# Kernel tuning notes

Hardware: AMD Instinct MI355X
Metric: run time of the kernel (lower is better)

## Reference

```python
"""Hybrid decoder trunk: 2 layers over a meta-token-prefixed sequence.

Inputs:
  x                : (BATCH, SEQ, D_MODEL) residual stream
  meta             : (N_META, D_MODEL) learned meta tokens, prepended before layer 0
  norm_mix_g       : (DEPTH, D_MODEL) pre-RMSNorm gains before each token mixer
  norm_mlp_g       : (DEPTH, D_MODEL) pre-RMSNorm gains before each channel mixer
  even_*           : params of even layers (retention + conformer conv head groups)
  odd_*            : params of odd layers (stick-breaking attention)
  mlp_w1, mlp_w2   : (DEPTH, D_MODEL, D_FF), (DEPTH, D_FF, D_MODEL) squared-ReLU MLP
Output: (BATCH, SEQ, D_MODEL) residual stream with meta positions dropped.
"""
import jax, jax.numpy as jnp
from jax import lax

D_MODEL = 1024
BATCH = 8
SEQ = 4096
DEPTH = 2

N_META = 16
CHUNK = 128
PAD_FRONT = (-N_META) % CHUNK
RET_HEADS = 4
RET_QK_DIM = D_MODEL // 8
RET_V_DIM = 2 * RET_QK_DIM
RET_QK_W = RET_HEADS * RET_QK_DIM
RET_V_W = RET_HEADS * RET_V_DIM
CONV_CH = D_MODEL
CONV_WIDTH = 31
MIX_IN_EVEN = 2 * RET_QK_W + 2 * RET_V_W + 2 * CONV_CH
MIX_OUT_EVEN = RET_V_W + CONV_CH
RET_DECAY_OFFSET = 5.0
ROPE_BASE = 10000.0
SB_HEADS = 16
SB_HEAD_DIM = D_MODEL // SB_HEADS
D_FF = 4 * D_MODEL
EPS = 1e-6
N_EVEN = (DEPTH + 1) // 2
N_ODD = DEPTH // 2


def rmsnorm(x, g):
    xf = x.astype(jnp.float32)
    y = xf * lax.rsqrt(jnp.mean(xf * xf, axis=-1, keepdims=True) + EPS) * g.astype(jnp.float32)
    return y.astype(x.dtype)


def layernorm(x, g, b):
    xf = x.astype(jnp.float32)
    mu = jnp.mean(xf, axis=-1, keepdims=True)
    var = jnp.mean(jnp.square(xf - mu), axis=-1, keepdims=True)
    y = (xf - mu) * lax.rsqrt(var + EPS) * g.astype(jnp.float32) + b.astype(jnp.float32)
    return y.astype(x.dtype)


def rotary(x):
    P, d = x.shape[1], x.shape[-1]
    half = d // 2
    inv_freq = ROPE_BASE ** (-jnp.arange(half, dtype=jnp.float32) / half)
    ang = jnp.arange(P, dtype=jnp.float32)[:, None] * inv_freq[None, :]
    cos = jnp.cos(ang)[None, :, None, :]
    sin = jnp.sin(ang)[None, :, None, :]
    x1, x2 = x[..., :half], x[..., half:]
    return jnp.concatenate([x1 * cos - x2 * sin, x1 * sin + x2 * cos], axis=-1)


def retention_chunkwise(q, k, v):
    b, P, H, dk = q.shape
    dv = v.shape[-1]
    n = P // CHUNK
    log_g = jnp.log1p(-jnp.exp2(-RET_DECAY_OFFSET - jnp.arange(H, dtype=jnp.float32)))
    idx = jnp.arange(CHUNK, dtype=jnp.float32)
    diff = idx[:, None] - idx[None, :]
    inner_decay = jnp.where(diff[None] >= 0, jnp.exp(jnp.maximum(diff, 0.0)[None] * log_g[:, None, None]), 0.0)
    qc = q.reshape(b, n, CHUNK, H, dk)
    kc = k.reshape(b, n, CHUNK, H, dk)
    vc = v.reshape(b, n, CHUNK, H, dv)
    scores = jnp.einsum('bnihd,bnjhd->bnhij', qc, kc) * inner_decay
    o_inner = jnp.einsum('bnhij,bnjhe->bnihe', scores, vc)
    k_dec = kc * jnp.exp((CHUNK - 1 - idx)[:, None] * log_g[None, :])[:, :, None]
    kv = jnp.einsum('bnjhd,bnjhe->nbhde', k_dec, vc)
    chunk_decay = jnp.exp(CHUNK * log_g)[None, :, None, None]

    def step(state, kv_n):
        return chunk_decay * state + kv_n, state

    _, prev = lax.scan(step, jnp.zeros((b, H, dk, dv), jnp.float32), kv)
    q_dec = qc * jnp.exp((idx + 1.0)[:, None] * log_g[None, :])[:, :, None]
    o_cross = jnp.einsum('bnihd,nbhde->bnihe', q_dec, prev)
    return (o_inner + o_cross).reshape(b, P, H, dv)


def head_groupnorm(o, g):
    mu = jnp.mean(o, axis=-1, keepdims=True)
    var = jnp.mean(jnp.square(o - mu), axis=-1, keepdims=True)
    return (o - mu) * lax.rsqrt(var + EPS) * g.astype(jnp.float32)


def conformer_conv(u, conv_w, conv_b, ln_g, ln_b):
    a, gate = jnp.split(u, 2, axis=-1)
    hdn = a * jax.nn.sigmoid(gate)
    y = lax.conv_general_dilated(
        hdn, conv_w[:, None, :].astype(hdn.dtype), window_strides=(1,),
        padding=[(CONV_WIDTH - 1, 0)], dimension_numbers=('NWC', 'WIO', 'NWC'),
        feature_group_count=CONV_CH)
    y = y + conv_b.astype(y.dtype)
    return jax.nn.silu(layernorm(y, ln_g, ln_b))


def even_mixer(h, w_in, gn_g, conv_w, conv_b, ln_g, ln_b, w_out):
    b, L, _ = h.shape
    proj = h @ w_in.astype(h.dtype)
    q, k, v, g, u = jnp.split(proj, [RET_QK_W, 2 * RET_QK_W, 2 * RET_QK_W + RET_V_W,
                                     2 * RET_QK_W + 2 * RET_V_W], axis=-1)
    pad = ((0, 0), (PAD_FRONT, 0), (0, 0), (0, 0))
    q = jnp.pad(q.astype(jnp.float32).reshape(b, L, RET_HEADS, RET_QK_DIM), pad)
    k = jnp.pad(k.astype(jnp.float32).reshape(b, L, RET_HEADS, RET_QK_DIM), pad)
    v = jnp.pad(v.astype(jnp.float32).reshape(b, L, RET_HEADS, RET_V_DIM), pad)
    q = rotary(q)
    k = rotary(k) * (RET_QK_DIM ** -0.5)
    o = retention_chunkwise(q, k, v)[:, PAD_FRONT:]
    o = head_groupnorm(o, gn_g).reshape(b, L, RET_V_W).astype(h.dtype)
    o = jax.nn.silu(g) * o
    c = conformer_conv(u, conv_w, conv_b, ln_g, ln_b)
    return jnp.concatenate([o, c], axis=-1) @ w_out.astype(h.dtype)


def stick_breaking(q, k, v, n_pad):
    b, H, P, d = q.shape
    n = P // CHUNK
    scale = d ** -0.5
    key_pos = jnp.arange(P)

    def block(i):
        qb = lax.dynamic_slice_in_dim(q, i * CHUNK, CHUNK, axis=2)
        z = jnp.einsum('bhqd,bhkd->bhqk', qb, k) * scale
        q_pos = i * CHUNK + jnp.arange(CHUNK)
        valid = (key_pos[None, :] < q_pos[:, None]) & (key_pos[None, :] >= n_pad)
        log_keep = jnp.where(valid, jax.nn.log_sigmoid(-z), 0.0)
        after = lax.cumsum(log_keep, axis=3, reverse=True) - log_keep
        w = jnp.where(valid, jnp.exp(jax.nn.log_sigmoid(z) + after), 0.0)
        return jnp.einsum('bhqk,bhkd->bhqd', w, v)

    out = lax.map(block, jnp.arange(n))
    return jnp.transpose(out, (1, 0, 3, 2, 4)).reshape(b, P, H, d)


def odd_mixer(h, w_qkv, qn_g, kn_g, w_o):
    b, L, _ = h.shape
    qkv = h @ w_qkv.astype(h.dtype)
    q, k, v = jnp.split(qkv, 3, axis=-1)
    q = rmsnorm(q.reshape(b, L, SB_HEADS, SB_HEAD_DIM), qn_g)
    k = rmsnorm(k.reshape(b, L, SB_HEADS, SB_HEAD_DIM), kn_g)
    v = v.reshape(b, L, SB_HEADS, SB_HEAD_DIM)
    pad = ((0, 0), (PAD_FRONT, 0), (0, 0), (0, 0))
    to_bhpd = lambda t: jnp.transpose(jnp.pad(t.astype(jnp.float32), pad), (0, 2, 1, 3))
    o = stick_breaking(to_bhpd(q), to_bhpd(k), to_bhpd(v), PAD_FRONT)[:, PAD_FRONT:]
    o = o.reshape(b, L, D_MODEL).astype(h.dtype)
    return o @ w_o.astype(h.dtype)


def sq_relu_mlp(h, w1, w2):
    return jnp.square(jax.nn.relu(h @ w1.astype(h.dtype))) @ w2.astype(h.dtype)


def setup_inputs(seed: int = 0) -> dict:
    key = jax.random.key(seed)
    ks = jax.random.split(key, 17)
    nrm = lambda kk, shape, s: jax.random.normal(kk, shape, jnp.float32) * s
    return {
        "x": nrm(ks[0], (BATCH, SEQ, D_MODEL), 1.0),
        "meta": nrm(ks[1], (N_META, D_MODEL), 1.0),
        "norm_mix_g": 1.0 + nrm(ks[2], (DEPTH, D_MODEL), 0.02),
        "norm_mlp_g": 1.0 + nrm(ks[3], (DEPTH, D_MODEL), 0.02),
        "even_w_in": nrm(ks[4], (N_EVEN, D_MODEL, MIX_IN_EVEN), D_MODEL ** -0.5),
        "even_ret_gn_g": 1.0 + nrm(ks[5], (N_EVEN, RET_HEADS, RET_V_DIM), 0.02),
        "even_conv_w": nrm(ks[6], (N_EVEN, CONV_WIDTH, CONV_CH), CONV_WIDTH ** -0.5),
        "even_conv_b": nrm(ks[7], (N_EVEN, CONV_CH), 0.01),
        "even_conv_ln_g": 1.0 + nrm(ks[8], (N_EVEN, CONV_CH), 0.02),
        "even_conv_ln_b": nrm(ks[9], (N_EVEN, CONV_CH), 0.01),
        "even_w_out": nrm(ks[10], (N_EVEN, MIX_OUT_EVEN, D_MODEL), MIX_OUT_EVEN ** -0.5),
        "odd_w_qkv": nrm(ks[11], (N_ODD, D_MODEL, 3 * D_MODEL), D_MODEL ** -0.5),
        "odd_q_norm_g": 1.0 + nrm(ks[12], (N_ODD, SB_HEAD_DIM), 0.02),
        "odd_k_norm_g": 1.0 + nrm(ks[13], (N_ODD, SB_HEAD_DIM), 0.02),
        "odd_w_o": nrm(ks[14], (N_ODD, D_MODEL, D_MODEL), D_MODEL ** -0.5),
        "mlp_w1": nrm(ks[15], (DEPTH, D_MODEL, D_FF), D_MODEL ** -0.5),
        "mlp_w2": nrm(ks[16], (DEPTH, D_FF, D_MODEL), D_FF ** -0.5),
    }


def reference(x, meta, norm_mix_g, norm_mlp_g, even_w_in, even_ret_gn_g, even_conv_w,
              even_conv_b, even_conv_ln_g, even_conv_ln_b, even_w_out, odd_w_qkv,
              odd_q_norm_g, odd_k_norm_g, odd_w_o, mlp_w1, mlp_w2):
    b = x.shape[0]
    meta_b = jnp.broadcast_to(meta[None].astype(x.dtype), (b, N_META, D_MODEL))
    h = jnp.concatenate([meta_b, x], axis=1)
    for layer in range(DEPTH):
        j = layer // 2
        hn = rmsnorm(h, norm_mix_g[layer])
        if layer % 2 == 0:
            mix = even_mixer(hn, even_w_in[j], even_ret_gn_g[j], even_conv_w[j], even_conv_b[j],
                             even_conv_ln_g[j], even_conv_ln_b[j], even_w_out[j])
        else:
            mix = odd_mixer(hn, odd_w_qkv[j], odd_q_norm_g[j], odd_k_norm_g[j], odd_w_o[j])
        h = h + mix
        h = h + sq_relu_mlp(rmsnorm(h, norm_mlp_g[layer]), mlp_w1[layer], mlp_w2[layer])
    return h[:, N_META:]
```

## Files before the change

### kernel.hip

```cpp
#include <hip/hip_runtime.h>
#include <hip/hip_cooperative_groups.h>
#include <cstdio>
#include <cstdint>
namespace cg = cooperative_groups;
__host__ __device__ __forceinline__ int rowbase(int pm) { return (pm >> 4) * 4224 + 128 + (pm & 15) * 256; }
namespace pg8 {
#define PG8_LAS __attribute__((address_space(3)))
typedef unsigned short bf16_t;
typedef short bf16x8 __attribute__((ext_vector_type(8)));
typedef float f32x4 __attribute__((ext_vector_type(4)));
typedef unsigned u32x4 __attribute__((ext_vector_type(4)));
constexpr int BM = 256, BK = 64, HALF = 128, HTB = HALF * BK * 2  , STAGE_BYTES = 8 * HTB, NXCD = 8, WGM = 8;

__host__ __device__ __forceinline__ int lds_byte(int r, int c) { const int st = (r >> 4) * 2 + (c >> 5), rr = r & 15, cc = c & 31, ob = rr * 64 + cc * 2; return st * 1024 + (ob ^ (((ob >> 9) & 1) << 5)); }
__host__ __device__ __forceinline__ void stage_rc(int b, int& R, int& C) { const int st = b / 1024, sb = b % 1024, swz = sb ^ (((sb >> 9) & 1) << 5); R = (st >> 1) * 16 + swz / 64; C = (st & 1) * 32 + (swz % 64) / 2; }
__host__ __device__ __forceinline__ int perm32(int rho) { const int n = rho >> 4, i = rho & 15; return 8 * (i >> 2) + 4 * n + (i & 3); }

struct Unit { int pm, pn; };
struct Gemm { const bf16_t* A; const bf16_t* Bt; int M, N, K; };

struct StaticOrder {
    int nM, nN, nwg, G, c;
    __host__ __device__ void init(int M, int N, int G_, int c_) { nM = M / BM; nN = N / BM; nwg = nM * nN; G = G_; c = c_; }
    __host__ __device__ bool next(int i, Unit& u) const {
// ... 144 lines not shown
constexpr size_t UNIT = (size_t)RP * 1024 * 2;
constexpr size_t WS_R0 = 0, WS_R1 = 2 * UNIT, WS_R2 = 3 * UNIT, WS_R3 = 4 * UNIT, WS_R4 = 5 * UNIT;
constexpr size_t WS_WIN = 6 * UNIT;
constexpr size_t WS_WOUT = WS_WIN + (size_t)5120 * 1024 * 2;
constexpr size_t WS_W1 = WS_WOUT + (size_t)1024 * 2048 * 2;
constexpr size_t WS_W2 = WS_W1 + 2 * (size_t)4096 * 1024 * 2;
constexpr size_t WS_WQKV = WS_W2 + 2 * (size_t)4096 * 1024 * 2;
constexpr size_t WS_WO = WS_WQKV + (size_t)3072 * 1024 * 2;
constexpr size_t WS_ROPE = WS_WO + (size_t)1024 * 1024 * 2;
constexpr size_t WS_SS = WS_ROPE + (size_t)PP * 64 * 8;
constexpr size_t SS_BYTES = (size_t)RP * 16 * 4;
constexpr size_t WS_METAH = WS_SS + 4 * SS_BYTES;
constexpr size_t WS_HM1 = WS_METAH;
constexpr size_t WS_HIDM = WS_HM1 + (size_t)16 * 1024 * 4;
constexpr size_t WS_HM2P = WS_HIDM + (size_t)16 * 4096 * 4;
constexpr size_t WS_END = WS_HM2P + (size_t)4 * 16 * 1024 * 4 + 16384;

__device__ __forceinline__ unsigned pk2(float a, float b) { f32x2 v = {a, b}; bf16x2v r = __builtin_convertvector(v, bf16x2v); return __builtin_bit_cast(unsigned, r); }
__device__ __forceinline__ float bf_lo(unsigned u) { return __uint_as_float(u << 16); }
__device__ __forceinline__ float bf_hi(unsigned u) { return __uint_as_float(u & 0xffff0000u); }
__device__ __forceinline__ float wave_sum(float v) {
#pragma unroll
    for (int o = 1; o < 64; o <<= 1) v += __shfl_xor(v, o);
    return v;
}
__device__ __forceinline__ float rs_of(const float* ssp, int row) {
    const f32x4* s = (const f32x4*)(ssp + (size_t)row * 16);
    const f32x4 a = (s[0] + s[1]) + (s[2] + s[3]);
    return rsqrtf(((a.x + a.y) + (a.z + a.w)) * (1.0f / 1024.0f) + 1e-6f);
}
__device__ __forceinline__ float lg2gamma(int h) { return h == 0 ? -0.04580368961312479f : h == 1 ? -0.02272007650008353f : h == 2 ? -0.011315313227834146f : -0.005646563141142063f; }
__device__ __forceinline__ float fexp2(float x) { return __builtin_amdgcn_exp2f(x); }
__device__ __forceinline__ float frcp(float x) { return __builtin_amdgcn_rcpf(x); }
__device__ __forceinline__ float sigmoidf_(float x) { return frcp(1.0f + fexp2(-1.4426950408889634f * x)); }
__device__ __forceinline__ int crow(int r, int h) { return (r & 3) + 8 * (r >> 2) + 4 * h; }
#define MFMA32(a, b, c) __builtin_amdgcn_mfma_f32_32x32x16_bf16((a), (b), (c), 0, 0, 0)
#define LDS_WAIT() asm volatile("s_waitcnt lgkmcnt(0)" ::: "memory")

__device__ __forceinline__ int l2p_in(int c) {
    if (c < 1024) { const int blk = c >> 9, cc = c & 511, head = cc >> 7, dd = cc & 127, n = dd >> 6, rem = dd & 63, wc = rem >> 4, fq = (rem >> 2) & 3, i = rem & 3;
        return blk * 512 + (head >> 1) * 256 + (head & 1) * 128 + wc * 32 + fq * 8 + n * 4 + i; }
    if (c < 3072) return c;
    const int cu = c - 3072, n = cu >> 10, ch = cu & 1023, pu = ch >> 7, r = ch & 127, bj = r >> 6, r2 = r & 63, wc = r2 >> 4, fq = (r2 >> 2) & 3, i = r2 & 3;
    return 3072 + pu * 256 + bj * 128 + wc * 32 + fq * 8 + n * 4 + i;
}
__device__ __forceinline__ int l2p_qkv(int c) {
    const int blk = c >> 10, cc = c & 1023, head = cc >> 6, d = cc & 63, pnp = head >> 2, wc = head & 3, bj = d >> 5, fq = (d >> 3) & 3, n = (d >> 2) & 1, i = d & 3;
    return blk * 1024 + pnp * 256 + bj * 128 + wc * 32 + fq * 8 + n * 4 + i;
}

typedef f32x4 AccT[2][2][4][2];

constexpr int RS_TAB_OFF = 140288;
__device__ __forceinline__ void build_rs_tab(const float* ssp, LAS float* tab, int rb, int wr, int wc, int fr, int fq) {
    const int t = (wr * 4 + wc) * 64 + fq * 16 + fr, row = t >> 1, half = t & 1;
    const f32x4* sp = (const f32x4*)(ssp + (size_t)(rb + row) * 16 + half * 8);
    const f32x4 a = sp[0] + sp[1];
    float sum = (a.x + a.y) + (a.z + a.w);
    sum += __shfl_xor(sum, 1);
    if (!half) tab[row] = rsqrtf(sum * (1.0f / 1024.0f) + 1e-6f);
    asm volatile("s_waitcnt lgkmcnt(0)" ::: "memory"); __builtin_amdgcn_s_barrier(); asm volatile("" ::: "memory");
}

struct EpiIn {
    static constexpr bool PERM = true, AFTER_DRAIN = false;
    const float* rsv; bf16_t *qk, *v, *gs, *hdn;
    __device__ __forceinline__ void operator()(const AccT& acc, const pg8::Unit& u, int wr, int wc, int fr, int fq) const {
        const int pn = u.pn, rb = rowbase(u.pm), pb = 128 + (u.pm & 15) * 256;
        float rsr[2][4];
#pragma unroll
        for (int ai = 0; ai < 2; ++ai)
#pragma unroll
            for (int m = 0; m < 4; ++m) rsr[ai][m] = rsv[rb + ai * 128 + wr * 64 + m * 16 + fr];
        float invf[4];
#pragma unroll
        for (int i = 0; i < 4; ++i) invf[i] = exp2f(-(float)(16 * wc + 4 * fq + i) * 0.20762050593046014f);
#pragma unroll
        for (int ai = 0; ai < 2; ++ai)
#pragma unroll
            for (int m = 0; m < 4; ++m) {
                const int loc = ai * 128 + wr * 64 + m * 16 + fr;
                const int row = rb + loc, p = pb + loc;
                const float rs = rsr[ai][m];
                if (pn < 4) {
                    float cs[4], sn[4];
#pragma unroll
                    for (int i = 0; i < 4; ++i) {
                        const float ang = (float)p * invf[i];
                        const float nrev = rintf(ang * 0.15915493667125702f);
                        float r = fmaf(ang, 0.15915493667125702f, -nrev); r = fmaf(ang, 6.4206382432985265e-09f, r);
                        cs[i] = __builtin_amdgcn_cosf(r); sn[i] = __builtin_amdgcn_sinf(r);
                    }
                    const float ip1 = (float)((p & 127) + 1);
#pragma unroll
                    for (int bj = 0; bj < 2; ++bj) {
                        const int head = 2 * (pn & 1) + bj;
                        const float lg = lg2gamma(head);
                        const float fac = (pn < 2) ? fexp2(ip1 * lg) : fexp2(-ip1 * lg) * 0.08838834764831845f;
                        const f32x4 x1 = acc[ai][bj][m][0] * rs, x2 = acc[ai][bj][m][1] * rs;
                        float y1[4], y2[4];
#pragma unroll
                        for (int i = 0; i < 4; ++i) { y1[i] = (x1[i] * cs[i] - x2[i] * sn[i]) * fac; y2[i] = (x1[i] * sn[i] + x2[i] * cs[i]) * fac; }
                        u32x4 w; w.x = pk2(y1[0], y1[1]); w.y = pk2(y1[2], y1[3]); w.z = pk2(y2[0], y2[1]); w.w = pk2(y2[2], y2[3]);
                        *(u32x4*)(qk + (size_t)row * 1024 + 256 * pn + 128 * bj + 32 * wc + 8 * fq) = w;
                    }
                } else if (pn < 8) {
#pragma unroll
                    for (int bj = 0; bj < 2; ++bj) {
                        const f32x4 a = acc[ai][bj][m][0] * rs, b = acc[ai][bj][m][1] * rs;
                        u32x4 w; w.x = pk2(a[0], a[1]); w.y = pk2(a[2], a[3]); w.z = pk2(b[0], b[1]); w.w = pk2(b[2], b[3]);
                        *(u32x4*)(v + (size_t)row * 1024 + 256 * (pn - 4) + 128 * bj + 32 * wc + 8 * fq) = w;
                    }
                } else if (pn < 12) {
#pragma unroll
                    for (int bj = 0; bj < 2; ++bj) {
                        f32x4 a = acc[ai][bj][m][0] * rs, b = acc[ai][bj][m][1] * rs;
#pragma unroll
                        for (int i = 0; i < 4; ++i) { a[i] = a[i] * sigmoidf_(a[i]); b[i] = b[i] * sigmoidf_(b[i]); }
                        u32x4 w; w.x = pk2(a[0], a[1]); w.y = pk2(a[2], a[3]); w.z = pk2(b[0], b[1]); w.w = pk2(b[2], b[3]);
                        *(u32x4*)(gs + (size_t)row * 1024 + 256 * (pn - 8) + 128 * bj + 32 * wc + 8 * fq) = w;
                    }
                } else {
#pragma unroll
                    for (int bj = 0; bj < 2; ++bj) {
                        const f32x4 a = acc[ai][bj][m][0] * rs, g = acc[ai][bj][m][1] * rs;
                        float o[4];
#pragma unroll
                        for (int i = 0; i < 4; ++i) o[i] = a[i] * sigmoidf_(g[i]);
                        u32x2 w; w.x = pk2(o[0], o[1]); w.y = pk2(o[2], o[3]);
                        *(u32x2*)(hdn + (size_t)row * 1024 + 128 * (pn - 12) + 64 * bj + 16 * wc + 4 * fq) = w;
                    }
                }
            }
    }
};

struct EpiRes {
    static constexpr bool PERM = true, AFTER_DRAIN = false;
    const float* bx; float* ox; bf16_t* hb; float* ssp; int write_aux;
    __device__ __forceinline__ void operator()(const AccT& acc, const pg8::Unit& u, int wr, int wc, int fr, int fq) const {
        const int col0 = u.pn * 256 + wc * 32 + 8 * fq, rb = rowbase(u.pm);
#pragma unroll
        for (int ai = 0; ai < 2; ++ai) {
            f32x4 base[4][2][2];
#pragma unroll
            for (int m = 0; m < 4; ++m) { const size_t off = (size_t)(u.pm * 256 + ai * 128 + wr * 64 + m * 16 + fr) * DM;
#pragma unroll
                for (int bj = 0; bj < 2; ++bj) { base[m][bj][0] = *(const f32x4*)(bx + off + col0 + 128 * bj); base[m][bj][1] = *(const f32x4*)(bx + off + col0 + 128 * bj + 4); } }
#pragma unroll
            for (int m = 0; m < 4; ++m) {
                const int loc = ai * 128 + wr * 64 + m * 16 + fr;
                const int row = rb + loc;
                const size_t off = (size_t)(u.pm * 256 + loc) * DM;
                float ss = 0.f;
#pragma unroll
                for (int bj = 0; bj < 2; ++bj) {
                    const f32x4 h0 = base[m][bj][0] + acc[ai][bj][m][0];
                    const f32x4 h1 = base[m][bj][1] + acc[ai][bj][m][1];
                    *(f32x4*)(ox + off + col0 + 128 * bj) = h0;
                    *(f32x4*)(ox + off + col0 + 128 * bj + 4) = h1;
                    if (write_aux) {
                        ss += (h0[0] * h0[0] + h0[1] * h0[1]) + (h0[2] * h0[2] + h0[3] * h0[3]) + (h1[0] * h1[0] + h1[1] * h1[1]) + (h1[2] * h1[2] + h1[3] * h1[3]);
                        u32x4 w; w.x = pk2(h0[0], h0[1]); w.y = pk2(h0[2], h0[3]); w.z = pk2(h1[0], h1[1]); w.w = pk2(h1[2], h1[3]);
                        *(u32x4*)(hb + (size_t)row * 1024 + col0 + 128 * bj) = w;
                    }
                }
                if (write_aux) {
                    ss += __shfl_xor(ss, 16); ss += __shfl_xor(ss, 32);
                    if (fq == 0) ssp[(size_t)row * 16 + u.pn * 4 + wc] = ss;
                }
            }
        }
    }
};

struct EpiUp {
    static constexpr bool PERM = true, AFTER_DRAIN = false;
    const float* ssp; bf16_t* hid; LAS float* tab;
    __device__ __forceinline__ void operator()(const AccT& acc, const pg8::Unit& u, int wr, int wc, int fr, int fq) const {
        const int col0 = u.pn * 256 + wc * 32 + 8 * fq, rb = rowbase(u.pm);
        build_rs_tab(ssp, tab, rb, wr, wc, fr, fq);
#pragma unroll
        for (int ai = 0; ai < 2; ++ai)
#pragma unroll
            for (int m = 0; m < 4; ++m) {
                const int loc = ai * 128 + wr * 64 + m * 16 + fr, row = rb + loc;
                const float rs = tab[loc];
#pragma unroll
                for (int bj = 0; bj < 2; ++bj) {
                    f32x4 a = acc[ai][bj][m][0] * rs, b = acc[ai][bj][m][1] * rs;
#pragma unroll
                    for (int i = 0; i < 4; ++i) { const float x = fmaxf(a[i], 0.f), y = fmaxf(b[i], 0.f); a[i] = x * x; b[i] = y * y; }
                    u32x4 w; w.x = pk2(a[0], a[1]); w.y = pk2(a[2], a[3]); w.z = pk2(b[0], b[1]); w.w = pk2(b[2], b[3]);
                    *(u32x4*)(hid + (size_t)row * DFF + col0 + 128 * bj) = w;
                }
            }
    }
};

struct EpiQkv {
    static constexpr bool PERM = true, AFTER_DRAIN = false;
    const float* ssp; const float* qg; const float* kg; bf16_t* qkv; LAS float* tab;
    __device__ __forceinline__ void operator()(const AccT& acc, const pg8::Unit& u, int wr, int wc, int fr, int fq) const {
        const int blk = u.pn >> 2, head = 4 * (u.pn & 3) + wc, rb = rowbase(u.pm);
        bf16_t* dst = qkv + (size_t)blk * (UNIT / 2);
        const float* gg = blk == 0 ? qg : kg;
        const f32x4 g00 = *(const f32x4*)(gg + 8 * fq), g01 = *(const f32x4*)(gg + 8 * fq + 4), g10 = *(const f32x4*)(gg + 32 + 8 * fq), g11 = *(const f32x4*)(gg + 32 + 8 * fq + 4);
        build_rs_tab(ssp, tab, rb, wr, wc, fr, fq);
        const float post = blk == 0 ? 0.18033688011112042f : 1.0f;
#pragma unroll
        for (int ai = 0; ai < 2; ++ai)
#pragma unroll
            for (int m = 0; m < 4; ++m) {
                const int loc = ai * 128 + wr * 64 + m * 16 + fr, row = rb + loc;
                const float rs = tab[loc];
                f32x4 v00 = acc[ai][0][m][0] * rs, v01 = acc[ai][0][m][1] * rs, v10 = acc[ai][1][m][0] * rs, v11 = acc[ai][1][m][1] * rs;
                if (blk < 2) {
                    const f32x4 t = v00 * v00 + v01 * v01 + v10 * v10 + v11 * v11;
                    float ss = (t[0] + t[1]) + (t[2] + t[3]);
                    ss += __shfl_xor(ss, 16); ss += __shfl_xor(ss, 32);
                    const float r2 = rsqrtf(ss * (1.0f / 64.0f) + 1e-6f) * post;
                    v00 = v00 * r2 * g00; v01 = v01 * r2 * g01; v10 = v10 * r2 * g10; v11 = v11 * r2 * g11;
                }
                u32x4 w0, w1;
                w0.x = pk2(v00[0], v00[1]); w0.y = pk2(v00[2], v00[3]); w0.z = pk2(v01[0], v01[1]); w0.w = pk2(v01[2], v01[3]);
                w1.x = pk2(v10[0], v10[1]); w1.y = pk2(v10[2], v10[3]); w1.z = pk2(v11[0], v11[1]); w1.w = pk2(v11[2], v11[3]);
                *(u32x4*)(dst + (size_t)row * 1024 + head * 64 + 8 * fq) = w0;
                *(u32x4*)(dst + (size_t)row * 1024 + head * 64 + 32 + 8 * fq) = w1;
            }
    }
};

struct Params {
    const float *x, *meta, *norm_mix_g, *norm_mlp_g, *even_w_in, *even_gn_g, *even_conv_w, *even_conv_b, *even_ln_g, *even_ln_b, *even_w_out,
        *odd_w_qkv, *odd_qn_g, *odd_kn_g, *odd_w_o, *mlp_w1, *mlp_w2;
    float* out; unsigned char* ws;
};
typedef const __attribute__((address_space(4))) Params CParams;
__device__ __forceinline__ CParams* kparams() { CParams* kp = (CParams*)__builtin_amdgcn_kernarg_segment_ptr(); asm volatile("" : "+s"(kp)); return kp; }
#define KP (*kparams())

template <int MODE>
__device__ __forceinline__ void p0_transpose_item(const float* W, int K, int N, bf16_t* WT, const float* gain, LAS float* scr, int item, int lane) {
    const int nblk = N / 32, kb = item / nblk, nb = item % nblk, k0 = 64 * kb, n0 = 32 * nb;
    float wv[32];
#pragma unroll
    for (int i = 0; i < 32; ++i) wv[i] = W[(size_t)(k0 + 2 * i + (lane >> 5)) * N + n0 + (lane & 31)];
#pragma unroll
    for (int i = 0; i < 32; ++i) { const int kk = 2 * i + (lane >> 5); float w = wv[i]; if (gain) w *= gain[k0 + kk]; scr[kk * 33 + (lane & 31)] = w; }
    LDS_WAIT();
    const int c = lane & 7;
#pragma unroll
    for (int j = 0; j < 4; ++j) { const int n = (lane >> 3) + 8 * j; const LAS float* s = scr + (8 * c) * 33 + n;
        const int lc = n0 + n; const int prow = MODE == 1 ? l2p_in(lc) : (MODE == 2 ? l2p_qkv(lc) : lc);
        u32x4 o; o.x = pk2(s[0 * 33], s[1 * 33]); o.y = pk2(s[2 * 33], s[3 * 33]); o.z = pk2(s[4 * 33], s[5 * 33]); o.w = pk2(s[6 * 33], s[7 * 33]);
        *(u32x4*)(WT + (size_t)prow * K + k0 + 8 * c) = o; }
    LDS_WAIT();
}

__device__ __forceinline__ void phase0(CParams& P, LAS unsigned char* lds, int tid) {
    const int lane = tid & 63, wave = tid >> 6;
    const int gw = blockIdx.x * 8 + wave, NGW = gridDim.x * 8;
    LAS float* scr = (LAS float*)(lds + wave * 16384);
    unsigned char* ws = P.ws;
    constexpr int I_IN = 16 * 160, I_OUT = 32 * 32, I_W1 = 16 * 128, I_W2 = 64 * 32, I_QKV = 16 * 96, I_O = 16 * 32;
    constexpr int NITEMS = I_IN + I_OUT + 2 * I_W1 + 2 * I_W2 + I_QKV + I_O;
    for (int it = gw; it < NITEMS; it += NGW) {
        int r = it;
        if (r < I_IN) { p0_transpose_item<1>(P.even_w_in, 1024, 5120, (bf16_t*)(ws + WS_WIN), P.norm_mix_g, scr, r, lane); continue; } r -= I_IN;
        if (r < I_OUT) { p0_transpose_item<0>(P.even_w_out, 2048, 1024, (bf16_t*)(ws + WS_WOUT), nullptr, scr, r, lane); continue; } r -= I_OUT;
        if (r < I_W1) { p0_transpose_item<0>(P.mlp_w1, 1024, 4096, (bf16_t*)(ws + WS_W1), P.norm_mlp_g, scr, r, lane); continue; } r -= I_W1;
        if (r < I_W1) { p0_transpose_item<0>(P.mlp_w1 + (size_t)1024 * 4096, 1024, 4096, (bf16_t*)(ws + WS_W1) + (size_t)4096 * 1024, P.norm_mlp_g + 1024, scr, r, lane); continue; } r -= I_W1;
        if (r < I_W2) { p0_transpose_item<0>(P.mlp_w2, 4096, 1024, (bf16_t*)(ws + WS_W2), nullptr, scr, r, lane); continue; } r -= I_W2;
        if (r < I_W2) { p0_transpose_item<0>(P.mlp_w2 + (size_t)1024 * 4096, 4096, 1024, (bf16_t*)(ws + WS_W2) + (size_t)4096 * 1024, nullptr, scr, r, lane); continue; } r -= I_W2;
        if (r < I_QKV) { p0_transpose_item<2>(P.odd_w_qkv, 1024, 3072, (bf16_t*)(ws + WS_WQKV), P.norm_mix_g + 1024, scr, r, lane); continue; } r -= I_QKV;
        p0_transpose_item<0>(P.odd_w_o, 1024, 1024, (bf16_t*)(ws + WS_WO), nullptr, scr, r, lane);
// ... 538 lines not shown
            }
            LAS unsigned* d = (LAS unsigned*)(lds + AT_VT + (dg * 8) * 144 + jp * 4);
            d[0 * 36] = (ra.x & 0xffffu) | (rb.x << 16); d[1 * 36] = (ra.x >> 16) | (rb.x & 0xffff0000u);
            d[2 * 36] = (ra.y & 0xffffu) | (rb.y << 16); d[3 * 36] = (ra.y >> 16) | (rb.y & 0xffff0000u);
            d[4 * 36] = (ra.z & 0xffffu) | (rb.z << 16); d[5 * 36] = (ra.z >> 16) | (rb.z & 0xffff0000u);
            d[6 * 36] = (ra.w & 0xffffu) | (rb.w << 16); d[7 * 36] = (ra.w >> 16) | (rb.w & 0xffff0000u);
        } else {
            if (T == 1 && (ku >> 3) >= 16) {
                const int r = (ku >> 3) - 16;
                const f32x4 s4 = *(const f32x4*)((const float*)(P.ws + WS_KSS) + r * 64 + 4 * h);
                const float n = rsqrtf(((s4.x + s4.y) + (s4.z + s4.w)) * (1.0f / 64.0f) + 1e-6f);
                const float* kr = (const float*)(P.ws + WS_KRAW) + (size_t)r * 1024 + h * 64 + (ku & 7) * 8;
                const f32x4 a0 = *(const f32x4*)kr * n * *(const f32x4*)(P.odd_kn_g + (ku & 7) * 8), a1 = *(const f32x4*)(kr + 4) * n * *(const f32x4*)(P.odd_kn_g + (ku & 7) * 8 + 4);
                rb.x = pk2(a0.x, a0.y); rb.y = pk2(a0.z, a0.w); rb.z = pk2(a1.x, a1.y); rb.w = pk2(a1.z, a1.w);
            }
            *(LAS u32x4*)(lds + AT_KS + (ku >> 3) * 144 + (ku & 7) * 16) = ra;
            *(LAS u32x4*)(lds + AT_KS + (32 + (ku >> 3)) * 144 + (ku & 7) * 16) = rb;
        }
        if (lane == 0) flags[w] = done ? 1u : 0u;
        __syncthreads();
        const u32x4 f0 = *(const LAS u32x4*)(lds + AT_FLAG), f1 = *(const LAS u32x4*)(lds + AT_FLAG + 16);
        const unsigned alld = (f0.x & f0.y) & (f0.z & f0.w) & (f1.x & f1.y) & (f1.z & f1.w);
        if (alld) break;
        if (T > 1) {
            const size_t kb = Rb + 64 * (T - 1);
            if (vrole) { ra = *(const u32x4*)(v + (kb + 2 * jp) * 1024 + h * 64 + dg * 8); rb = *(const u32x4*)(v + (kb + 2 * jp + 1) * 1024 + h * 64 + dg * 8); }
            else { ra = *(const u32x4*)(k + (kb + (ku >> 3)) * 1024 + h * 64 + (ku & 7) * 8); rb = *(const u32x4*)(k + (kb + 32 + (ku >> 3)) * 1024 + h * 64 + (ku & 7) * 8); }
        }
        if (!done && 64 * T <= qrow0 + 30) {
            const bool needmask = (64 * T + 63 >= qrow0) || (T == 1);
#pragma unroll
            for (int st = 1; st >= 0; --st) {
                if (64 * T + 32 * st >= qrow0 + 31) continue;
                f32x16 x;
#pragma unroll
                for (int r = 0; r < 16; ++r) x[r] = 0.f;
#pragma unroll
                for (int s = 0; s < 4; ++s) {
                    const bf16x8 a = *(const LAS bf16x8*)(lds + AT_KS + (32 * st + l32) * 144 + (16 * s + 8 * hh) * 2);
                    x = MFMA32(a, qf[s], x);
                }
                u32x4 p0, p1;
                if (T == 1) sb_subtile<2>(x, C, hh, 64 * T + 32 * st, qrow0 + l32, p0, p1);
                else if (needmask) sb_subtile<1>(x, C, hh, 64 * T + 32 * st, qrow0 + l32, p0, p1);
                else sb_subtile<0>(x, C, hh, 0, 0, p0, p1);
                const bf16x8 pb0 = __builtin_bit_cast(bf16x8, p0), pb1 = __builtin_bit_cast(bf16x8, p1);
#pragma unroll
                for (int dt = 0; dt < 2; ++dt) {
                    const LAS unsigned char* vp = lds + AT_VT + (32 * dt + l32) * 144 + (32 * st + 4 * hh) * 2;
                    const s16x4 lo0 = *(const LAS s16x4*)(vp), hi0 = *(const LAS s16x4*)(vp + 16), lo1 = *(const LAS s16x4*)(vp + 32), hi1 = *(const LAS s16x4*)(vp + 48);
                    O[dt] = MFMA32(__builtin_shufflevector(lo0, hi0, 0, 1, 2, 3, 4, 5, 6, 7), pb0, O[dt]);
                    O[dt] = MFMA32(__builtin_shufflevector(lo1, hi1, 0, 1, 2, 3, 4, 5, 6, 7), pb1, O[dt]);
                }
            }
            done = (__ballot(C >= 1e-37f) == 0ull);
        }
    }
    LAS unsigned char* ost = lds + AT_OST + w * 4352;
#pragma unroll
    for (int dt = 0; dt < 2; ++dt)
#pragma unroll
        for (int g = 0; g < 4; ++g) {
            u32x2 o; o.x = pk2(O[dt][4 * g], O[dt][4 * g + 1]); o.y = pk2(O[dt][4 * g + 2], O[dt][4 * g + 3]);
            *(LAS u32x2*)(ost + l32 * 136 + (32 * dt + 8 * g + 4 * hh) * 2) = o;
        }
    LDS_WAIT();
    if (wvalid) {
#pragma unroll
        for (int it = 0; it < 8; ++it) {
            const int row = 4 * it + (lane >> 4), part = lane & 15;
            const u32x2 val = *(const LAS u32x2*)(ost + row * 136 + part * 8);
            *(u32x2*)(ao + (Rb + qrow0 + row) * 1024 + h * 64 + part * 4) = val;
        }
    }
    LDS_WAIT();
}

constexpr size_t WS_BAR = WS_HM2P + (size_t)16 * 1024 * 4;
#define XB_TMO      128
#define XB_XCNT(j)  (256  + 64 * (j))
#define XB_XSUB(j)  (1280 + 64 * (j))
#define XB_XGEN(j)  (2304 + 64 * (j))
#define XB_TOP      3328
#define XB_TOPGEN   3392
#define XCD_BAR_WORDS 3456
#define XB_SPIN_CAP (1u << 18)

__device__ __forceinline__ unsigned xb_ld(unsigned* p)              { return __hip_atomic_load(p, __ATOMIC_RELAXED, __HIP_MEMORY_SCOPE_AGENT); }
__device__ __forceinline__ unsigned xb_add(unsigned* p, unsigned v) { return __hip_atomic_fetch_add(p, v, __ATOMIC_RELAXED, __HIP_MEMORY_SCOPE_AGENT); }
__device__ __forceinline__ unsigned xb_xcc_id() { return (unsigned)__builtin_amdgcn_s_getreg((3 << 11) | 20) & 0xFu; }
#define XB_SPIN(cond, bar) do { unsigned _sp = 0; while (cond) { __builtin_amdgcn_s_sleep(1); \
    if ((++_sp & 255u) == 0u) { if (xb_ld(&(bar)[XB_TMO])) break; if (_sp > XB_SPIN_CAP) { atomicAdd(&(bar)[XB_TMO], 1u); break; } } } } while (0)

struct XcdBarrier {
    unsigned* bar; unsigned x;
    volatile LAS unsigned* st;
};

__device__ __forceinline__ XcdBarrier xcd_barrier_post(unsigned* bar, volatile LAS unsigned* st) {
    XcdBarrier b; b.bar = bar; b.x = xb_xcc_id(); b.st = st;
    if (threadIdx.x == 0) (void)xb_add(&bar[XB_XCNT(b.x)], 1u);
    return b;
}
__device__ __forceinline__ void xcd_barrier_complete(unsigned* bar, unsigned x, unsigned& nloc, unsigned& nx) {
    const unsigned G = gridDim.x * gridDim.y * gridDim.z;
    unsigned sum, cnt, mine, sp = 0u;
    for (;;) {
        sum = 0u; cnt = 0u; mine = 0u;
// ... 26 lines not shown
            __builtin_amdgcn_fence(__ATOMIC_ACQUIRE, "agent");
            xb_add(&bar[XB_XGEN(b.x)], 1u);
            asm volatile("s_waitcnt vmcnt(0)" ::: "memory");
        } else {
            XB_SPIN(xb_ld(&bar[XB_XGEN(b.x)]) == gen, bar);
            __builtin_amdgcn_fence(__ATOMIC_ACQUIRE, "agent");
            asm volatile("s_waitcnt vmcnt(0)" ::: "memory");
        }
    }
    __syncthreads();
}

#define GEMM_PHASE(EPI, Aptr, Bptr, N_, K_, E_) do { pg8::Gemm g_{(const pg8::bf16_t*)(Aptr), (const pg8::bf16_t*)(Bptr), NB * SEQ, (N_), (K_)}; pg8::StaticOrder S_; S_.init(NB * SEQ, (N_), (int)gridDim.x, (int)blockIdx.x); \
    pg8::gemm_phase<EPI, pg8::StaticOrder, true, true>(lds, g_, S_, E_); } while (0)
#define META_TASKS(FN, NT) do { RETID(); for (int t_ = blockIdx.x; t_ < (NT); t_ += gridDim.x) FN(KP, lds, t_, tid); asm volatile("s_waitcnt vmcnt(0)" ::: "memory"); __syncthreads(); } while (0)

__global__ void __launch_bounds__(NTHR) mega_fwd(Params Punused) {
    extern __shared__ __attribute__((aligned(16))) unsigned char lds_raw[];
    LAS unsigned char* lds = (LAS unsigned char*)lds_raw;
    cg::grid_group grid = cg::this_grid();
    int tid = threadIdx.x;
#define RETID() do { tid = threadIdx.x; asm volatile("" : "+v"(tid)); } while (0)
#define ws (KP.ws)
#define ss1 ((float*)(ws + WS_SS) + (size_t)RP * 16)
#define ss2 ((float*)(ws + WS_SS) + (size_t)RP * 32)
#define ss3 ((float*)(ws + WS_SS) + (size_t)RP * 48)
    volatile LAS unsigned* bst = (volatile LAS unsigned*)(lds + 139264);
    if (tid < 2) bst[tid] = 0u;
#define GBAR() xcd_barrier(xbar)
    RETID();
    if (blockIdx.x == 0) for (int i = tid; i < XCD_BAR_WORDS; i += NTHR) ((volatile unsigned*)(ws + WS_BAR))[i] = 0u;
    phase0(KP, lds, tid);
    grid.sync();
    const XcdBarrier xbar = xcd_barrier_post((unsigned*)(ws + WS_BAR), bst);
    META_TASKS(meta_in, 320);
    { EpiIn E{(const float*)(ws + WS_SS), (bf16_t*)(ws + WS_R4), (bf16_t*)(ws + WS_R1), (bf16_t*)(ws + WS_R2), (bf16_t*)(ws + WS_R3)};
      GEMM_PHASE(EpiIn, ws + WS_R0, ws + WS_WIN, 5120, 1024, E); }
    GBAR();
    RETID();
    for (int it = blockIdx.x; it < 996 + 1025 + 4; it += gridDim.x) {
        if (it < 996) ret_partial_item(KP, lds, it, tid);
        else if (it == 996) conv_item<16>(KP, lds, 0, PADF, tid);
        else if (it < 996 + 1025) { const int ci = it - 997; conv_item<32>(KP, lds, ci >> 7, 128 + 32 * (ci & 127), tid); }
        else ret_out_item(KP, lds, it - (996 + 1025), tid);
    }
    GBAR();
    RETID();
    ret_scan(KP, tid);
    GBAR();
    RETID();
    for (int it = blockIdx.x; it < NB * 32 * 4; it += gridDim.x) ret_out_item(KP, lds, (it >> 7) * 132 + 4 + (it & 127), tid);
    GBAR();
    META_TASKS(meta_out, 256);
    { EpiRes E{KP.x, KP.out, (bf16_t*)(ws + WS_R4), ss1, 1};
      GEMM_PHASE(EpiRes, ws + WS_R0, ws + WS_WOUT, 1024, 2048, E); }
    GBAR();
    META_TASKS(meta_up, 256);
    { EpiUp E{ss1, (bf16_t*)(ws + WS_R0), (LAS float*)(lds + RS_TAB_OFF)}; GEMM_PHASE(EpiUp, ws + WS_R4, ws + WS_W1, 4096, 1024, E); }
    GBAR();
    META_TASKS(meta_down, 256);
    { EpiRes E{KP.out, KP.out, (bf16_t*)(ws + WS_R4), ss2, 1};
      GEMM_PHASE(EpiRes, ws + WS_R0, ws + WS_W2, 1024, 4096, E); }
    GBAR();
    META_TASKS(meta_kv, 128);
    { EpiQkv E{ss2, KP.odd_qn_g, KP.odd_kn_g, (bf16_t*)(ws + WS_R0), (LAS float*)(lds + RS_TAB_OFF)};
      GEMM_PHASE(EpiQkv, ws + WS_R4, ws + WS_WQKV, 3072, 1024, E); }
    GBAR();
    RETID();
    for (int it = blockIdx.x; it < NB * 16 * 17; it += gridDim.x) attn_item(KP, lds, it, tid);
    GBAR();
    { EpiRes E{KP.out, KP.out, (bf16_t*)(ws + WS_R4), ss3, 1};
      GEMM_PHASE(EpiRes, ws + WS_R2, ws + WS_WO, 1024, 1024, E); }
    GBAR();
    { EpiUp E{ss3, (bf16_t*)(ws + WS_R0), (LAS float*)(lds + RS_TAB_OFF)}; GEMM_PHASE(EpiUp, ws + WS_R4, ws + WS_W1 + (size_t)4096 * 1024 * 2, 4096, 1024, E); }
    GBAR();
    { EpiRes E{KP.out, KP.out, nullptr, nullptr, 0};
      GEMM_PHASE(EpiRes, ws + WS_R0, ws + WS_W2 + (size_t)4096 * 1024 * 2, 1024, 4096, E); }
#undef ws
#undef ss1
#undef ss2
#undef ss3
}

extern "C" void kernel_launch(void* const* d_in, const int* in_sizes, int n_in, void* d_out, int out_size, void* d_ws, size_t ws_size, hipStream_t stream) {
    static int grid_blocks = 0;
    if (grid_blocks == 0) {
        if (n_in != 17 || ws_size < WS_END) { fprintf(stderr, "kernel_launch: unexpected inputs (n_in %d, ws %zu, need %zu)\n", n_in, ws_size, (size_t)WS_END); grid_blocks = -1; return; }
        int dev = 0, cus = 0, per_cu = 0;
        (void)hipGetDevice(&dev);
        (void)hipDeviceGetAttribute(&cus, hipDeviceAttributeMultiprocessorCount, dev);
        if (hipFuncSetAttribute((const void*)mega_fwd, hipFuncAttributeMaxDynamicSharedMemorySize, LDS_BYTES) != hipSuccess) fprintf(stderr, "kernel_launch: hipFuncSetAttribute failed\n");
        if (hipOccupancyMaxActiveBlocksPerMultiprocessor(&per_cu, (const void*)mega_fwd, NTHR, LDS_BYTES) != hipSuccess || per_cu < 1) { fprintf(stderr, "kernel_launch: occupancy query gave %d; using 1\n", per_cu); per_cu = 1; }
        (void)hipGetLastError();
        if (cus <= 0) cus = 256;
        grid_blocks = cus * per_cu;
    }
    if (grid_blocks < 0) return;
    Params p{};
    const float** pp = (const float**)&p;
    for (int i = 0; i < 17; ++i) pp[i] = (const float*)d_in[i];
    p.out = (float*)d_out; p.ws = (unsigned char*)d_ws;
    void* args[] = {&p};
    hipError_t e = hipLaunchCooperativeKernel((const void*)mega_fwd, dim3(grid_blocks), dim3(NTHR), args, LDS_BYTES, stream);
    if (e != hipSuccess) fprintf(stderr, "cooperative launch failed: %s (grid %d)\n", hipGetErrorString(e), grid_blocks);
}
```

Before: 2.261 ms.

## Keep residual stream in bf16 between layers and overlap rs-table loads

The residual epilogues now read and write the intermediate residual stream only as bf16 in the workspace, dropping the fp32 residual round-trips through the output buffer. Only the final GEMM writes fp32 output. The up and QKV epilogues issue their sum-of-squares loads early and do squared-ReLU and per-head norm math before the barrier, using rs^2 and rs scaling identities. Attention's early-exit ballot moves inside the loop. This cuts global memory traffic, but rounding the residual to bf16 at every stage changes numerics.

```diff
diff --git a/kernel.hip b/kernel.hip
--- a/kernel.hip
+++ b/kernel.hip
@@ -220,13 +220,17 @@
 typedef f32x4 AccT[2][2][4][2];
 
 constexpr int RS_TAB_OFF = 140288;
-__device__ __forceinline__ void build_rs_tab(const float* ssp, LAS float* tab, int rb, int wr, int wc, int fr, int fq) {
-    const int t = (wr * 4 + wc) * 64 + fq * 16 + fr, row = t >> 1, half = t & 1;
-    const f32x4* sp = (const f32x4*)(ssp + (size_t)(rb + row) * 16 + half * 8);
-    const f32x4 a = sp[0] + sp[1];
+struct RsIssue { f32x4 a0, a1; int row, half; };
+__device__ __forceinline__ RsIssue rs_tab_issue(const float* ssp, int rb, int wr, int wc, int fr, int fq) {
+    RsIssue r; const int t = (wr * 4 + wc) * 64 + fq * 16 + fr; r.row = t >> 1; r.half = t & 1;
+    const f32x4* sp = (const f32x4*)(ssp + (size_t)(rb + r.row) * 16 + r.half * 8);
+    r.a0 = sp[0]; r.a1 = sp[1]; return r;
+}
+__device__ __forceinline__ void rs_tab_finish(const RsIssue& r, LAS float* tab) {
+    const f32x4 a = r.a0 + r.a1;
     float sum = (a.x + a.y) + (a.z + a.w);
     sum += __shfl_xor(sum, 1);
-    if (!half) tab[row] = rsqrtf(sum * (1.0f / 1024.0f) + 1e-6f);
+    if (!r.half) tab[r.row] = rsqrtf(sum * (1.0f / 1024.0f) + 1e-6f);
     asm volatile("s_waitcnt lgkmcnt(0)" ::: "memory"); __builtin_amdgcn_s_barrier(); asm volatile("" ::: "memory");
 }
 
@@ -303,41 +307,69 @@
     }
 };
 
+template <bool BASE_F32, bool OUT_F32>
 struct EpiRes {
     static constexpr bool PERM = true, AFTER_DRAIN = false;
-    const float* bx; float* ox; bf16_t* hb; float* ssp; int write_aux;
+    const float* bx; float* ox; bf16_t* hb; float* ssp;
     __device__ __forceinline__ void operator()(const AccT& acc, const pg8::Unit& u, int wr, int wc, int fr, int fq) const {
         const int col0 = u.pn * 256 + wc * 32 + 8 * fq, rb = rowbase(u.pm);
-#pragma unroll
-        for (int ai = 0; ai < 2; ++ai) {
-            f32x4 base[4][2][2];
-#pragma unroll
-            for (int m = 0; m < 4; ++m) { const size_t off = (size_t)(u.pm * 256 + ai * 128 + wr * 64 + m * 16 + fr) * DM;
-#pragma unroll
-                for (int bj = 0; bj < 2; ++bj) { base[m][bj][0] = *(const f32x4*)(bx + off + col0 + 128 * bj); base[m][bj][1] = *(const f32x4*)(bx + off + col0 + 128 * bj + 4); } }
-#pragma unroll
-            for (int m = 0; m < 4; ++m) {
-                const int loc = ai * 128 + wr * 64 + m * 16 + fr;
-                const int row = rb + loc;
-                const size_t off = (size_t)(u.pm * 256 + loc) * DM;
-                float ss = 0.f;
-#pragma unroll
-                for (int bj = 0; bj < 2; ++bj) {
-                    const f32x4 h0 = base[m][bj][0] + acc[ai][bj][m][0];
-                    const f32x4 h1 = base[m][bj][1] + acc[ai][bj][m][1];
-                    *(f32x4*)(ox + off + col0 + 128 * bj) = h0;
-                    *(f32x4*)(ox + off + col0 + 128 * bj + 4) = h1;
-                    if (write_aux) {
+        if (BASE_F32) {
+#pragma unroll
+            for (int ai = 0; ai < 2; ++ai) {
+                f32x4 base[4][2][2];
+#pragma unroll
+                for (int m = 0; m < 4; ++m) { const size_t off = (size_t)(u.pm * 256 + ai * 128 + wr * 64 + m * 16 + fr) * DM;
+#pragma unroll
+                    for (int bj = 0; bj < 2; ++bj) { base[m][bj][0] = *(const f32x4*)(bx + off + col0 + 128 * bj); base[m][bj][1] = *(const f32x4*)(bx + off + col0 + 128 * bj + 4); } }
+#pragma unroll
+                for (int m = 0; m < 4; ++m) {
+                    const int row = rb + ai * 128 + wr * 64 + m * 16 + fr;
+                    float ss = 0.f;
+#pragma unroll
+                    for (int bj = 0; bj < 2; ++bj) {
+                        const f32x4 h0 = base[m][bj][0] + acc[ai][bj][m][0], h1 = base[m][bj][1] + acc[ai][bj][m][1];
                         ss += (h0[0] * h0[0] + h0[1] * h0[1]) + (h0[2] * h0[2] + h0[3] * h0[3]) + (h1[0] * h1[0] + h1[1] * h1[1]) + (h1[2] * h1[2] + h1[3] * h1[3]);
                         u32x4 w; w.x = pk2(h0[0], h0[1]); w.y = pk2(h0[2], h0[3]); w.z = pk2(h1[0], h1[1]); w.w = pk2(h1[2], h1[3]);
                         *(u32x4*)(hb + (size_t)row * 1024 + col0 + 128 * bj) = w;
                     }
-                }
-                if (write_aux) {
                     ss += __shfl_xor(ss, 16); ss += __shfl_xor(ss, 32);
                     if (fq == 0) ssp[(size_t)row * 16 + u.pn * 4 + wc] = ss;
                 }
             }
+        } else {
+            u32x4 base[2][4][2];
+#pragma unroll
+            for (int ai = 0; ai < 2; ++ai)
+#pragma unroll
+                for (int m = 0; m < 4; ++m) { const int row = rb + ai * 128 + wr * 64 + m * 16 + fr;
+#pragma unroll
+                    for (int bj = 0; bj < 2; ++bj) base[ai][m][bj] = *(const u32x4*)(hb + (size_t)row * 1024 + col0 + 128 * bj); }
+#pragma unroll
+            for (int ai = 0; ai < 2; ++ai)
+#pragma unroll
+                for (int m = 0; m < 4; ++m) {
+                    const int loc = ai * 128 + wr * 64 + m * 16 + fr, row = rb + loc;
+                    const size_t off = (size_t)(u.pm * 256 + loc) * DM;
+                    float ss = 0.f;
+#pragma unroll
+                    for (int bj = 0; bj < 2; ++bj) {
+                        const u32x4 bv = base[ai][m][bj];
+                        const f32x4 h0 = (f32x4){bf_lo(bv.x), bf_hi(bv.x), bf_lo(bv.y), bf_hi(bv.y)} + acc[ai][bj][m][0];
+                        const f32x4 h1 = (f32x4){bf_lo(bv.z), bf_hi(bv.z), bf_lo(bv.w), bf_hi(bv.w)} + acc[ai][bj][m][1];
+                        if (OUT_F32) {
+                            *(f32x4*)(ox + off + col0 + 128 * bj) = h0;
+                            *(f32x4*)(ox + off + col0 + 128 * bj + 4) = h1;
+                        } else {
+                            ss += (h0[0] * h0[0] + h0[1] * h0[1]) + (h0[2] * h0[2] + h0[3] * h0[3]) + (h1[0] * h1[0] + h1[1] * h1[1]) + (h1[2] * h1[2] + h1[3] * h1[3]);
+                            u32x4 w; w.x = pk2(h0[0], h0[1]); w.y = pk2(h0[2], h0[3]); w.z = pk2(h1[0], h1[1]); w.w = pk2(h1[2], h1[3]);
+                            *(u32x4*)(hb + (size_t)row * 1024 + col0 + 128 * bj) = w;
+                        }
+                    }
+                    if (!OUT_F32) {
+                        ss += __shfl_xor(ss, 16); ss += __shfl_xor(ss, 32);
+                        if (fq == 0) ssp[(size_t)row * 16 + u.pn * 4 + wc] = ss;
+                    }
+                }
         }
     }
 };
@@ -345,20 +377,31 @@
 struct EpiUp {
     static constexpr bool PERM = true, AFTER_DRAIN = false;
     const float* ssp; bf16_t* hid; LAS float* tab;
-    __device__ __forceinline__ void operator()(const AccT& acc, const pg8::Unit& u, int wr, int wc, int fr, int fq) const {
+    __device__ __forceinline__ void operator()(const AccT& acc_, const pg8::Unit& u, int wr, int wc, int fr, int fq) const {
+        AccT& acc = const_cast<AccT&>(acc_);
         const int col0 = u.pn * 256 + wc * 32 + 8 * fq, rb = rowbase(u.pm);
-        build_rs_tab(ssp, tab, rb, wr, wc, fr, fq);
+        const RsIssue ri = rs_tab_issue(ssp, rb, wr, wc, fr, fq);
+#pragma unroll
+        for (int ai = 0; ai < 2; ++ai)
+#pragma unroll
+            for (int bj = 0; bj < 2; ++bj)
+#pragma unroll
+                for (int m = 0; m < 4; ++m)
+#pragma unroll
+                    for (int n = 0; n < 2; ++n) { f32x4 t = acc[ai][bj][m][n];
+#pragma unroll
+                        for (int i = 0; i < 4; ++i) t[i] = fmaxf(t[i], 0.f);
+                        acc[ai][bj][m][n] = t * t; }
+        rs_tab_finish(ri, tab);
 #pragma unroll
         for (int ai = 0; ai < 2; ++ai)
 #pragma unroll
             for (int m = 0; m < 4; ++m) {
                 const int loc = ai * 128 + wr * 64 + m * 16 + fr, row = rb + loc;
-                const float rs = tab[loc];
+                const float rs = tab[loc], rs2 = rs * rs;
 #pragma unroll
                 for (int bj = 0; bj < 2; ++bj) {
-                    f32x4 a = acc[ai][bj][m][0] * rs, b = acc[ai][bj][m][1] * rs;
-#pragma unroll
-                    for (int i = 0; i < 4; ++i) { const float x = fmaxf(a[i], 0.f), y = fmaxf(b[i], 0.f); a[i] = x * x; b[i] = y * y; }
+                    const f32x4 a = acc[ai][bj][m][0] * rs2, b = acc[ai][bj][m][1] * rs2;
                     u32x4 w; w.x = pk2(a[0], a[1]); w.y = pk2(a[2], a[3]); w.z = pk2(b[0], b[1]); w.w = pk2(b[2], b[3]);
                     *(u32x4*)(hid + (size_t)row * DFF + col0 + 128 * bj) = w;
                 }
@@ -374,7 +417,18 @@
         bf16_t* dst = qkv + (size_t)blk * (UNIT / 2);
         const float* gg = blk == 0 ? qg : kg;
         const f32x4 g00 = *(const f32x4*)(gg + 8 * fq), g01 = *(const f32x4*)(gg + 8 * fq + 4), g10 = *(const f32x4*)(gg + 32 + 8 * fq), g11 = *(const f32x4*)(gg + 32 + 8 * fq + 4);
-        build_rs_tab(ssp, tab, rb, wr, wc, fr, fq);
+        const RsIssue ri = rs_tab_issue(ssp, rb, wr, wc, fr, fq);
+        float ssr[2][4];
+#pragma unroll
+        for (int ai = 0; ai < 2; ++ai)
+#pragma unroll
+            for (int m = 0; m < 4; ++m) {
+                const f32x4 t = acc[ai][0][m][0] * acc[ai][0][m][0] + acc[ai][0][m][1] * acc[ai][0][m][1] + acc[ai][1][m][0] * acc[ai][1][m][0] + acc[ai][1][m][1] * acc[ai][1][m][1];
+                float ss = (t[0] + t[1]) + (t[2] + t[3]);
+                ss += __shfl_xor(ss, 16); ss += __shfl_xor(ss, 32);
+                ssr[ai][m] = ss;
+            }
+        rs_tab_finish(ri, tab);
         const float post = blk == 0 ? 0.18033688011112042f : 1.0f;
 #pragma unroll
         for (int ai = 0; ai < 2; ++ai)
@@ -382,14 +436,11 @@
             for (int m = 0; m < 4; ++m) {
                 const int loc = ai * 128 + wr * 64 + m * 16 + fr, row = rb + loc;
                 const float rs = tab[loc];
-                f32x4 v00 = acc[ai][0][m][0] * rs, v01 = acc[ai][0][m][1] * rs, v10 = acc[ai][1][m][0] * rs, v11 = acc[ai][1][m][1] * rs;
+                f32x4 v00 = acc[ai][0][m][0], v01 = acc[ai][0][m][1], v10 = acc[ai][1][m][0], v11 = acc[ai][1][m][1];
                 if (blk < 2) {
-                    const f32x4 t = v00 * v00 + v01 * v01 + v10 * v10 + v11 * v11;
-                    float ss = (t[0] + t[1]) + (t[2] + t[3]);
-                    ss += __shfl_xor(ss, 16); ss += __shfl_xor(ss, 32);
-                    const float r2 = rsqrtf(ss * (1.0f / 64.0f) + 1e-6f) * post;
-                    v00 = v00 * r2 * g00; v01 = v01 * r2 * g01; v10 = v10 * r2 * g10; v11 = v11 * r2 * g11;
-                }
+                    const float sc = rs * rsqrtf(rs * rs * ssr[ai][m] * (1.0f / 64.0f) + 1e-6f) * post;
+                    v00 = v00 * sc * g00; v01 = v01 * sc * g01; v10 = v10 * sc * g10; v11 = v11 * sc * g11;
+                } else { v00 = v00 * rs; v01 = v01 * rs; v10 = v10 * rs; v11 = v11 * rs; }
                 u32x4 w0, w1;
                 w0.x = pk2(v00[0], v00[1]); w0.y = pk2(v00[2], v00[3]); w0.z = pk2(v01[0], v01[1]); w0.w = pk2(v01[2], v01[3]);
                 w1.x = pk2(v10[0], v10[1]); w1.y = pk2(v10[2], v10[3]); w1.z = pk2(v11[0], v11[1]); w1.w = pk2(v11[2], v11[3]);
@@ -1034,8 +1085,8 @@
                     O[dt] = MFMA32(__builtin_shufflevector(lo0, hi0, 0, 1, 2, 3, 4, 5, 6, 7), pb0, O[dt]);
                     O[dt] = MFMA32(__builtin_shufflevector(lo1, hi1, 0, 1, 2, 3, 4, 5, 6, 7), pb1, O[dt]);
                 }
-            }
-            done = (__ballot(C >= 1e-37f) == 0ull);
+                if (__ballot(C >= 1e-37f) == 0ull) { done = true; break; }
+            }
         }
     }
     LAS unsigned char* ost = lds + AT_OST + w * 4352;
@@ -1168,15 +1219,15 @@
     for (int it = blockIdx.x; it < NB * 32 * 4; it += gridDim.x) ret_out_item(KP, lds, (it >> 7) * 132 + 4 + (it & 127), tid);
     GBAR();
     META_TASKS(meta_out, 256);
-    { EpiRes E{KP.x, KP.out, (bf16_t*)(ws + WS_R4), ss1, 1};
-      GEMM_PHASE(EpiRes, ws + WS_R0, ws + WS_WOUT, 1024, 2048, E); }
+    { typedef EpiRes<true, false> EpiR0; EpiR0 E{KP.x, nullptr, (bf16_t*)(ws + WS_R4), ss1};
+      GEMM_PHASE(EpiR0, ws + WS_R0, ws + WS_WOUT, 1024, 2048, E); }
     GBAR();
     META_TASKS(meta_up, 256);
     { EpiUp E{ss1, (bf16_t*)(ws + WS_R0), (LAS float*)(lds + RS_TAB_OFF)}; GEMM_PHASE(EpiUp, ws + WS_R4, ws + WS_W1, 4096, 1024, E); }
     GBAR();
     META_TASKS(meta_down, 256);
-    { EpiRes E{KP.out, KP.out, (bf16_t*)(ws + WS_R4), ss2, 1};
-      GEMM_PHASE(EpiRes, ws + WS_R0, ws + WS_W2, 1024, 4096, E); }
+    { typedef EpiRes<false, false> EpiR1; EpiR1 E{nullptr, nullptr, (bf16_t*)(ws + WS_R4), ss2};
+      GEMM_PHASE(EpiR1, ws + WS_R0, ws + WS_W2, 1024, 4096, E); }
     GBAR();
     META_TASKS(meta_kv, 128);
     { EpiQkv E{ss2, KP.odd_qn_g, KP.odd_kn_g, (bf16_t*)(ws + WS_R0), (LAS float*)(lds + RS_TAB_OFF)};
@@ -1185,13 +1236,13 @@
     RETID();
     for (int it = blockIdx.x; it < NB * 16 * 17; it += gridDim.x) attn_item(KP, lds, it, tid);
     GBAR();
-    { EpiRes E{KP.out, KP.out, (bf16_t*)(ws + WS_R4), ss3, 1};
-      GEMM_PHASE(EpiRes, ws + WS_R2, ws + WS_WO, 1024, 1024, E); }
+    { typedef EpiRes<false, false> EpiR1; EpiR1 E{nullptr, nullptr, (bf16_t*)(ws + WS_R4), ss3};
+      GEMM_PHASE(EpiR1, ws + WS_R2, ws + WS_WO, 1024, 1024, E); }
     GBAR();
     { EpiUp E{ss3, (bf16_t*)(ws + WS_R0), (LAS float*)(lds + RS_TAB_OFF)}; GEMM_PHASE(EpiUp, ws + WS_R4, ws + WS_W1 + (size_t)4096 * 1024 * 2, 4096, 1024, E); }
     GBAR();
-    { EpiRes E{KP.out, KP.out, nullptr, nullptr, 0};
-      GEMM_PHASE(EpiRes, ws + WS_R0, ws + WS_W2 + (size_t)4096 * 1024 * 2, 1024, 4096, E); }
+    { typedef EpiRes<false, true> EpiR2; EpiR2 E{nullptr, KP.out, (bf16_t*)(ws + WS_R4), nullptr};
+      GEMM_PHASE(EpiR2, ws + WS_R0, ws + WS_W2 + (size_t)4096 * 1024 * 2, 1024, 4096, E); }
 #undef ws
 #undef ss1
 #undef ss2
```

New measurement: 2.128 ms. 5.9% less time.
